# Optimization experiments

Measured on AMD Instinct MI355X. Metric: run time of the kernel, lower is better.

The kernel has to match this reference:

```python
"""Hybrid decoder trunk: interleaved MoBA block-sparse attention / Conformer convolution layers, each followed by a PEER product-key expert channel mixer.

Inputs: x (BATCH, SEQ, D_MODEL) float32 plus learned parameters (see setup_inputs).
Output: (BATCH, SEQ, D_MODEL).
Layer i uses mixer (i mod 2): 0 -> MoBA attention with a shared T5 relative-position bias, 1 -> Conformer convolution module.
Every layer: x += mixer(rmsnorm(x)); x += peer(rmsnorm(x)). Final rmsnorm.
"""
import math
import jax, jax.numpy as jnp
from jax import lax

D_MODEL = 1024
BATCH = 4
SEQ = 8192
DEPTH = 2

N_MIXERS = 2
N_HEADS = 16
HEAD_DIM = D_MODEL // N_HEADS
MOBA_BLOCK = 256
MOBA_TOPK = 3
Q_CHUNK = 64
REL_BUCKETS = 32
REL_MAX_DIST = 128
CONV_WIDTH = 31
PEER_HEADS = 8
PEER_NKEYS = 128
PEER_NEXPERTS = PEER_NKEYS * PEER_NKEYS
PEER_KEY_DIM = 256
PEER_HALF = PEER_KEY_DIM // 2
PEER_TOPK = 16
PEER_CHUNK = 128
EPS = 1e-6
NEG = -1e30


def rmsnorm(x, g):
    xf = x.astype(jnp.float32)
    y = xf * lax.rsqrt(jnp.mean(xf * xf, axis=-1, keepdims=True) + EPS)
    return (y * g.astype(jnp.float32)).astype(x.dtype)


def layernorm(x, g, b):
    xf = x.astype(jnp.float32)
    mu = jnp.mean(xf, axis=-1, keepdims=True)
    var = jnp.mean(jnp.square(xf - mu), axis=-1, keepdims=True)
    y = (xf - mu) * lax.rsqrt(var + EPS)
    return (y * g.astype(jnp.float32) + b.astype(jnp.float32)).astype(x.dtype)


def t5_bucket(dist):
    """dist = q_pos - k_pos (int32); causal T5 bucketing into REL_BUCKETS buckets."""
    max_exact = REL_BUCKETS // 2
    d = jnp.maximum(dist, 0)
    df = jnp.maximum(d, 1).astype(jnp.float32)
    large = max_exact + (jnp.log(df / max_exact) / math.log(REL_MAX_DIST / max_exact)
                         * (REL_BUCKETS - max_exact)).astype(jnp.int32)
    large = jnp.minimum(large, REL_BUCKETS - 1)
    return jnp.where(d < max_exact, d, large)


def moba_attention(h, w_qkv, w_o, rel_bias):
    B, S, D = h.shape
    qkv = h @ w_qkv
    q, k, v = jnp.split(qkv, 3, axis=-1)
    to_heads = lambda t: t.reshape(B, S, N_HEADS, HEAD_DIM).transpose(0, 2, 1, 3)
    q, k, v = to_heads(q), to_heads(k), to_heads(v)
    nb = -(-S // MOBA_BLOCK)
    pad = nb * MOBA_BLOCK - S
    k = jnp.pad(k, ((0, 0), (0, 0), (0, pad), (0, 0)))
    v = jnp.pad(v, ((0, 0), (0, 0), (0, pad), (0, 0)))
    k_blocks = k.reshape(B, N_HEADS, nb, MOBA_BLOCK, HEAD_DIM)
    v_blocks = v.reshape(B, N_HEADS, nb, MOBA_BLOCK, HEAD_DIM)
    k_mean = jnp.mean(k_blocks.astype(jnp.float32), axis=3).astype(k.dtype)
    n_sel = min(MOBA_TOPK, nb)
    scale = HEAD_DIM ** -0.5
    b_ix = jnp.arange(B)[:, None, None, None]
    h_ix = jnp.arange(N_HEADS)[:, None, None, None]
    blk_pos = jnp.arange(MOBA_BLOCK, dtype=jnp.int32)
    n_chunks = S // Q_CHUNK

    def chunk(c):
        q0 = c * Q_CHUNK
        own = q0 // MOBA_BLOCK
        qc = lax.dynamic_slice_in_dim(q, q0, Q_CHUNK, axis=2)
        q_pos = q0 + jnp.arange(Q_CHUNK, dtype=jnp.int32)
        gate = jnp.einsum('bhqd,bhnd->bhqn', qc, k_mean).astype(jnp.float32)
        past = jnp.arange(nb) < own
        gate = jnp.where(past, gate, NEG)
        _, sel = lax.top_k(gate, n_sel)
        sel_valid = sel < own
        k_sel = k_blocks[b_ix, jnp.arange(N_HEADS)[None, :, None, None], sel]
        v_sel = v_blocks[b_ix, jnp.arange(N_HEADS)[None, :, None, None], sel]
        s_sel = jnp.einsum('bhqd,bhqnkd->bhqnk', qc, k_sel).astype(jnp.float32) * scale
        k_pos_sel = sel[..., None] * MOBA_BLOCK + blk_pos
        bucket_sel = t5_bucket(q_pos[None, None, :, None, None] - k_pos_sel)
        bias_sel = rel_bias[h_ix[None], bucket_sel].astype(jnp.float32)
        s_sel = jnp.where(sel_valid[..., None], s_sel + bias_sel, NEG)
        k_own = lax.dynamic_slice_in_dim(k, own * MOBA_BLOCK, MOBA_BLOCK, axis=2)
        v_own = lax.dynamic_slice_in_dim(v, own * MOBA_BLOCK, MOBA_BLOCK, axis=2)
        s_own = jnp.einsum('bhqd,bhkd->bhqk', qc, k_own).astype(jnp.float32) * scale
        dist_own = q_pos[:, None] - (own * MOBA_BLOCK + blk_pos)[None, :]
        bias_own = rel_bias[:, t5_bucket(dist_own)].astype(jnp.float32)
        s_own = jnp.where(dist_own >= 0, s_own + bias_own[None], NEG)
        logits = jnp.concatenate([s_own, s_sel.reshape(B, N_HEADS, Q_CHUNK, n_sel * MOBA_BLOCK)], axis=-1)
        p = jax.nn.softmax(logits, axis=-1)
        p_own = p[..., :MOBA_BLOCK].astype(v.dtype)
        p_sel = p[..., MOBA_BLOCK:].reshape(B, N_HEADS, Q_CHUNK, n_sel, MOBA_BLOCK).astype(v.dtype)
        return (jnp.einsum('bhqk,bhkd->bhqd', p_own, v_own)
                + jnp.einsum('bhqnk,bhqnkd->bhqd', p_sel, v_sel))

    outs = lax.map(chunk, jnp.arange(n_chunks, dtype=jnp.int32))
    o = outs.transpose(1, 0, 3, 2, 4).reshape(B, S, D)
    return o @ w_o


def conformer_conv(h, w_pw1, b_pw1, w_dw, b_dw, ln_g, ln_b, w_pw2, b_pw2):
    a = h @ w_pw1 + b_pw1
    val, gate = jnp.split(a, 2, axis=-1)
    u = val * jax.nn.sigmoid(gate)
    u = lax.conv_general_dilated(u, w_dw[:, None, :], window_strides=(1,),
                                 padding=[(CONV_WIDTH - 1, 0)],
                                 dimension_numbers=('NWC', 'WIO', 'NWC'),
                                 feature_group_count=D_MODEL) + b_dw
    u = jax.nn.silu(layernorm(u, ln_g, ln_b))
    return u @ w_pw2 + b_pw2


def peer(h, w_pq, sub_keys, expert_u, expert_v):
    B, S, D = h.shape
    T = B * S
    xt = h.reshape(T, D)
    q = (xt @ w_pq).reshape(T, PEER_HEADS, 2, PEER_HALF)
    s = jnp.einsum('thcd,hcnd->thcn', q, sub_keys).astype(jnp.float32)
    top_s, top_i = lax.top_k(s, PEER_TOPK)
    cand_s = top_s[:, :, 0, :, None] + top_s[:, :, 1, None, :]
    cand_i = top_i[:, :, 0, :, None] * PEER_NKEYS + top_i[:, :, 1, None, :]
    best_s, best_pos = lax.top_k(cand_s.reshape(T, PEER_HEADS, PEER_TOPK * PEER_TOPK), PEER_TOPK)
    experts = jnp.take_along_axis(cand_i.reshape(T, PEER_HEADS, PEER_TOPK * PEER_TOPK), best_pos, axis=-1)
    gates = jax.nn.softmax(best_s, axis=-1)
    nc = T // PEER_CHUNK

    def chunk(args):
        xc, ec, gc = args
        u = expert_u[ec]
        act = jax.nn.gelu(jnp.einsum('cd,chkd->chk', xc, u))
        w = gc.astype(xc.dtype) * act
        return jnp.einsum('chk,chkd->cd', w, expert_v[ec])

    out = lax.map(chunk, (xt.reshape(nc, PEER_CHUNK, D),
                          experts.reshape(nc, PEER_CHUNK, PEER_HEADS, PEER_TOPK),
                          gates.reshape(nc, PEER_CHUNK, PEER_HEADS, PEER_TOPK)))
    return out.reshape(B, S, D)


def setup_inputs(seed: int = 0) -> dict:
    key = jax.random.key(seed)
    ks = jax.random.split(key, 24)
    n_attn = (DEPTH + 1) // 2
    n_conv = DEPTH // 2
    D = D_MODEL
    nrm = lambda k, shape, s: jax.random.normal(k, shape, jnp.float32) * s
    return {
        "x": nrm(ks[0], (BATCH, SEQ, D), 1.0),
        "rel_bias": nrm(ks[1], (N_HEADS, REL_BUCKETS), 0.2),
        "norm_mix": 1.0 + nrm(ks[2], (DEPTH, D), 0.05),
        "norm_ffn": 1.0 + nrm(ks[3], (DEPTH, D), 0.05),
        "attn_w_qkv": nrm(ks[4], (n_attn, D, 3 * D), D ** -0.5),
        "attn_w_o": nrm(ks[5], (n_attn, D, D), D ** -0.5),
        "conv_w_pw1": nrm(ks[6], (n_conv, D, 2 * D), D ** -0.5),
        "conv_b_pw1": nrm(ks[7], (n_conv, 2 * D), 0.01),
        "conv_w_dw": nrm(ks[8], (n_conv, CONV_WIDTH, D), CONV_WIDTH ** -0.5),
        "conv_b_dw": nrm(ks[9], (n_conv, D), 0.01),
        "conv_ln_g": 1.0 + nrm(ks[10], (n_conv, D), 0.05),
        "conv_ln_b": nrm(ks[11], (n_conv, D), 0.01),
        "conv_w_pw2": nrm(ks[12], (n_conv, D, D), D ** -0.5),
        "conv_b_pw2": nrm(ks[13], (n_conv, D), 0.01),
        "peer_w_q": nrm(ks[14], (DEPTH, D, PEER_HEADS * PEER_KEY_DIM), D ** -0.5),
        "peer_sub_keys": nrm(ks[15], (DEPTH, PEER_HEADS, 2, PEER_NKEYS, PEER_HALF), PEER_HALF ** -0.5),
        "peer_u": nrm(ks[16], (DEPTH, PEER_NEXPERTS, D), D ** -0.5),
        "peer_v": nrm(ks[17], (DEPTH, PEER_NEXPERTS, D), (PEER_HEADS * PEER_TOPK) ** -0.5),
        "norm_final": 1.0 + nrm(ks[18], (D,), 0.05),
    }


def reference(x, rel_bias, norm_mix, norm_ffn, attn_w_qkv, attn_w_o,
              conv_w_pw1, conv_b_pw1, conv_w_dw, conv_b_dw, conv_ln_g, conv_ln_b,
              conv_w_pw2, conv_b_pw2, peer_w_q, peer_sub_keys, peer_u, peer_v, norm_final):
    for i in range(DEPTH):
        h = rmsnorm(x, norm_mix[i])
        j = i // N_MIXERS
        if i % N_MIXERS == 0:
            mix = moba_attention(h, attn_w_qkv[j], attn_w_o[j], rel_bias)
        else:
            mix = conformer_conv(h, conv_w_pw1[j], conv_b_pw1[j], conv_w_dw[j], conv_b_dw[j],
                                 conv_ln_g[j], conv_ln_b[j], conv_w_pw2[j], conv_b_pw2[j])
        x = x + mix
        h = rmsnorm(x, norm_ffn[i])
        x = x + peer(h, peer_w_q[i], peer_sub_keys[i], peer_u[i], peer_v[i])
    return rmsnorm(x, norm_final)
```

## Files before the change

kernel.hip:

```cpp
#include <hip/hip_runtime.h>
#include <hip/hip_cooperative_groups.h>
#include <cstdio>
#include <cstdint>
namespace cg = cooperative_groups;

constexpr int BATCH = 4, SEQ = 8192, DM = 1024, NTOK = BATCH * SEQ;
constexpr int NHEAD = 16, HD = 64, MBLK = 256, NBLK = SEQ / MBLK;
constexpr int CONVW = 31;
constexpr int PH = 8, PNK = 128, PKD = 256, PHALF = 128, PTOPK = 16, NEXP = PNK * PNK;
constexpr float EPS = 1e-6f;
constexpr float LOG2E = 1.4426950408889634f;
constexpr float QSCALE = 0.125f * LOG2E;

constexpr int LDS_WTAB = 163328;
__device__ __forceinline__ int fresh_tid() {
    extern __shared__ __attribute__((aligned(16))) unsigned char lds_base_[];
    const unsigned hw = (unsigned)__builtin_amdgcn_s_getreg((5 << 11) | 4) & 63u;
    const int wv = __builtin_amdgcn_readfirstlane((int)*(volatile __attribute__((address_space(3))) unsigned*)((__attribute__((address_space(3))) unsigned char*)lds_base_ + LDS_WTAB + 4 * hw));
    int ln; asm volatile("v_mbcnt_lo_u32_b32 %0, -1, 0\n\tv_mbcnt_hi_u32_b32 %0, -1, %0" : "=v"(ln));
    int t = (wv << 6) | ln; asm volatile("" : "+v"(t)); return t; }
__device__ __forceinline__ int fresh_zero() { int z = 0; asm volatile("" : "+s"(z)); return z; }
namespace pg8 {
#define PG8_LAS __attribute__((address_space(3)))
typedef unsigned short bf16_t;
// ... 361 lines not shown
            else XB_SPIN(xb_ld(&bar[XB_TOPGEN]) == tg, bar);
            __builtin_amdgcn_fence(__ATOMIC_ACQUIRE, "agent");
            xb_add(&bar[XB_XGEN(b.x)], 1u);
            asm volatile("s_waitcnt vmcnt(0)" ::: "memory");
        } else {
            XB_SPIN(xb_ld(&bar[XB_XGEN(b.x)]) == gen, bar);
            __builtin_amdgcn_fence(__ATOMIC_ACQUIRE, "agent");
            asm volatile("s_waitcnt vmcnt(0)" ::: "memory");
        }
    }
    __syncthreads();
}

struct XcdInfo { int idx, nx, rank, nloc; };
constexpr int PSL = 4;
constexpr int LDS_ATTQ = 163200;
constexpr size_t WS_ATTQ = 18432;
constexpr int LDS_XCC = 163824;
__device__ __forceinline__ XcdInfo xcd_info(const unsigned* census, const unsigned char* lds) {
    const int xcc = (int)*(const unsigned*)(lds + LDS_XCC); XcdInfo xi; xi.rank = (int)*(const unsigned*)(lds + LDS_XCC + 4); xi.idx = 0; xi.nx = 0; xi.nloc = 1;
    for (int j = 0; j < 16; ++j) { const int cj = (int)census[j]; if (cj > 0) { xi.nx++; if (j < xcc) xi.idx++; } if (j == xcc && cj > 0) xi.nloc = cj; }
    return xi;
}

__device__ __forceinline__ void p0_transpose_item(const float* W, int ldw, int K, int N, const float* gain, bf16* WT, int mode, LAS float* scr, int item, int lane) {
    const int nblk = N / 32, kb = item / nblk, nb = item % nblk, k0 = 64 * kb, n0 = 32 * nb;
#pragma unroll 8
    for (int i = 0; i < 32; ++i) { const int kk = 2 * i + (lane >> 5); const float g = gain ? gain[k0 + kk] : 1.0f; scr[kk * 33 + (lane & 31)] = W[(size_t)(k0 + kk) * ldw + n0 + (lane & 31)] * g; }
    asm volatile("s_waitcnt lgkmcnt(0)" ::: "memory");
    const int c = lane & 7;
// ... 25 lines not shown
#pragma unroll
        for (int q = 0; q < 2; ++q) { const f32x4* xr = (const f32x4*)(A.x + (size_t)ms[q] * DM) + lane;
#pragma unroll
            for (int j = 0; j < 4; ++j) v[q][j] = xr[64 * j]; }
#pragma unroll
        for (int q = 0; q < 2; ++q) { const int m = ms[q]; float s = 0.f;
#pragma unroll
            for (int j = 0; j < 4; ++j) s += (v[q][j].x * v[q][j].x + v[q][j].y * v[q][j].y) + (v[q][j].z * v[q][j].z + v[q][j].w * v[q][j].w);
            s = wave_sum(s);
            if (lane == 0) ((float*)(ws + WS_RINV0))[m] = 1.0f / sqrtf(s * (1.0f / DM) + EPS);
            v2u* o8 = (v2u*)((bf16*)(ws + WS_R0) + (size_t)m * DM) + lane;
#pragma unroll
            for (int j = 0; j < 4; ++j) { v2u w; w.x = pk2(v[q][j].x, v[q][j].y); w.y = pk2(v[q][j].z, v[q][j].w); o8[64 * j] = w; } }
    }
    const size_t gt = (size_t)gw * 64 + lane, NGT = (size_t)NGW * 64;
    for (int rr0 = gw; rr0 < 4 * NEXP; rr0 += 2 * NGW) {
        f32x4 a[2][4]; int rrs[2]; rrs[0] = rr0; rrs[1] = (rr0 + NGW < 4 * NEXP) ? rr0 + NGW : rr0;
#pragma unroll
        for (int q = 0; q < 2; ++q) { const int rr = rrs[q]; const int e = rr & (NEXP - 1), tbl = (rr >> 14) & 1, layer = rr >> 15;
            const float* src = (tbl ? A.peer_v : A.peer_u) + ((size_t)layer * NEXP + e) * DM + lane * 16;
#pragma unroll
            for (int j = 0; j < 4; ++j) a[q][j] = *(const f32x4*)(src + 4 * j); }
#pragma unroll
        for (int q = 0; q < 2; ++q) { const int rr = rrs[q]; const int e = rr & (NEXP - 1), tbl = (rr >> 14) & 1, layer = rr >> 15;
            if (!tbl) { const float* gain = A.norm_ffn + layer * 1024 + lane * 16;
#pragma unroll
                for (int j = 0; j < 4; ++j) a[q][j] *= *(const f32x4*)(gain + 4 * j); }
            float scale; v2u o;
            {
                float ss = 0.f;
#pragma unroll
                for (int j = 0; j < 4; ++j) ss += (a[q][j].x * a[q][j].x + a[q][j].y * a[q][j].y) + (a[q][j].z * a[q][j].z + a[q][j].w * a[q][j].w);
                ss = wave_sum(ss); const float rms = sqrtf(ss * (1.0f / 1024.0f));
                scale = rms > 0.f ? 0.35f * rms : 1.0f; const float inv = 1.0f / scale; o.x = 0u; o.y = 0u;
#pragma unroll
                for (int j = 0; j < 4; ++j)
#pragma unroll
                    for (int i = 0; i < 4; ++i) { int qv = (int)rintf(a[q][j][i] * inv); qv = qv > 7 ? 7 : (qv < -7 ? -7 : qv); const int k = 4 * j + i;
                        if (k < 8) o.x |= ((unsigned)qv & 15u) << (4 * k); else o.y |= ((unsigned)qv & 15u) << (4 * (k - 8)); }
            }
            if (q == 0 || rrs[1] != rrs[0]) {
                *(v2u*)(ws + WS_P8 + ((size_t)((layer * 2 + tbl) * 4 + (lane >> 4)) * NEXP + e) * 128 + (lane & 15) * 8) = o;
                if (lane == 0) ((float*)(ws + WS_PSC))[(layer * 2 + tbl) * NEXP + e] = scale; } }
    }
    for (size_t i = gt; i < (size_t)2 * PH * 2 * PNK * PHALF / 8; i += NGT) {
        const f32x4 a = *(const f32x4*)(A.sub_keys + i * 8), b = *(const f32x4*)(A.sub_keys + i * 8 + 4);
        v4u o; o.x = pk2(a.x, a.y); o.y = pk2(a.z, a.w); o.z = pk2(b.x, b.y); o.w = pk2(b.z, b.w);
        *(v4u*)((bf16*)(ws + WS_SUBK) + i * 8) = o;
    }
}

__device__ __forceinline__ void kstats_item(const bf16* KB, float* kmean, float* knmax, int item, int lane) {
    const bf16* base = KB + (size_t)item * 8 * 2048 + lane * 8;
    float cs[32]; float nmax = 0.f;
#pragma unroll
    for (int i = 0; i < 32; ++i) cs[i] = 0.f;
    for (int t = 0; t < 8; ++t) { float ss = 0.f;
#pragma unroll
        for (int ks = 0; ks < 4; ++ks) { const v4u w = *(const v4u*)(base + (size_t)t * 2048 + ks * 512);
            const float e0 = bflo(w.x), e1 = bfhi(w.x), e2 = bflo(w.y), e3 = bfhi(w.y), e4 = bflo(w.z), e5 = bfhi(w.z), e6 = bflo(w.w), e7 = bfhi(w.w);
            cs[8 * ks + 0] += e0; cs[8 * ks + 1] += e1; cs[8 * ks + 2] += e2; cs[8 * ks + 3] += e3; cs[8 * ks + 4] += e4; cs[8 * ks + 5] += e5; cs[8 * ks + 6] += e6; cs[8 * ks + 7] += e7;
            ss += ((e0 * e0 + e1 * e1) + (e2 * e2 + e3 * e3)) + ((e4 * e4 + e5 * e5) + (e6 * e6 + e7 * e7)); }
        ss += __shfl_xor(ss, 32); nmax = fmaxf(nmax, ss); }
#pragma unroll
// ... 209 lines not shown
}
template <int BX, int BY, int TOT> __device__ __forceinline__ void merge_top16(int (&v)[TOT]) {
#pragma unroll
    for (int i = 0; i < 16; ++i) v[BX + i] = imax(v[BX + i], v[BY + 15 - i]);
    bitonic_merge16_desc<BX, TOT>(v);
}
__device__ __forceinline__ void cross_half_top16(int (&v)[16]) {
    int p[16];
#pragma unroll
    for (int i = 0; i < 16; ++i) p[i] = __shfl_xor(v[i], 32);
#pragma unroll
    for (int i = 0; i < 16; ++i) v[i] = imax(v[i], p[15 - i]);
    bitonic_merge16_desc<0, 16>(v);
}

constexpr int TK_KEYS = 0  , TK_SCR = 65536  ;

__device__ __forceinline__ void topk_stage_keys(unsigned char* lds, const bf16* subk_h, int tid) {
    for (int p = tid; p < 4096; p += NTHREADS) { const int c = p >> 11, n = (p >> 4) & 127, d8 = p & 15; const v4u w = *(const v4u*)(subk_h + (size_t)p * 8);
        *(v4u*)(lds + TK_KEYS + (((c * 4 + (n >> 5)) * 8 + (d8 >> 1)) * 1024 + ((d8 & 1) * 32 + (n & 31)) * 16)) = w; }
}

__device__ __forceinline__ void topk_wave(unsigned char* lds, const bf16* PQ, const float* slab, unsigned short* EXPO, float* GATE, int tok0, int h, int wave, int lane) {
    const int r = lane & 31, hh = lane >> 5; const int tok = tok0 + r;
    int keys[2][16];
#pragma unroll
    for (int c = 0; c < 2; ++c) {
        bf16x8 qf[8];
        const bf16* qrow = PQ + (size_t)tok * 2048 + h * 256 + c * 128 + hh * 8;
#pragma unroll
// ... 150 lines not shown
        const float inv = m > 0.f ? 119.0f / m : 0.f;
        const int q0 = (int)rintf(w0 * inv), q1 = (int)rintf(w1 * inv), q2 = (int)rintf(w2 * inv), q3 = (int)rintf(w3 * inv);
        const int l0 = ((q0 + 8) & 15) - 8, l1 = ((q1 + 8) & 15) - 8, l2 = ((q2 + 8) & 15) - 8, l3 = ((q3 + 8) & 15) - 8;
        const int h0 = (q0 - l0) >> 4, h1 = (q1 - l1) >> 4, h2 = (q2 - l2) >> 4, h3 = (q3 - l3) >> 4;
        unsigned ph = (((unsigned)h0 & 15u) | (((unsigned)h1 & 15u) << 4) | (((unsigned)h2 & 15u) << 8) | (((unsigned)h3 & 15u) << 12)) << sh;
        unsigned pl = (((unsigned)l0 & 15u) | (((unsigned)l1 & 15u) << 4) | (((unsigned)l2 & 15u) << 8) | (((unsigned)l3 & 15u) << 12)) << sh;
        ph |= (unsigned)dppi<0xB1>((int)ph); pl |= (unsigned)dppi<0xB1>((int)pl);
        if ((j & 1) == 0) *(v2u*)(WQ + ((size_t)tok * 8 + (j >> 2)) * 4 + ((j >> 1) & 1) * 2) = (v2u){ph, pl};
        if (j == 0) WSC[tok] = m * (1.0f / 119.0f);
    }
}

#define PV_IDS(T, E0, E1) do { E0 = *(const v4u*)(EXPO + (size_t)(T) * 128 + g * 16); E1 = *(const v4u*)(EXPO + (size_t)(T) * 128 + g * 16 + 8); } while (0)
#define PV_ROWS(T, R, E0, E1, WQ_, WS_, XVA, XVB) do { _Pragma("unroll") for (int i_ = 0; i_ < 16; ++i_) { if (MODE == 2) R[i_] = (v4u){u16at(E0, E1, i_), E0.x, E1.y + i_, c16}; else R[i_] = *(const v4u*)(Vsl + ((u16at(E0, E1, i_) << 7) | c16)); } \
    WQ_ = *(const v4u*)(WQ + ((size_t)(T) * 8 + g) * 4); WS_ = WSC[(T)]; \
    { const bf16* xp_ = xin + (size_t)(T) * 1024 + sl * 256 + c * 32 + 2 * g; XVA = *(const unsigned*)xp_; XVB = *(const unsigned*)(xp_ + 16); } } while (0)
#define PV_BFI(M, X, Y) (((X) & (M)) | ((Y) & ~(M)))
#define PV_TR8(R, B, D, T) do { \
    const unsigned a0_ = __builtin_amdgcn_perm(R[B + 4].D, R[B + 0].D, 0x05040100u), a4_ = __builtin_amdgcn_perm(R[B + 4].D, R[B + 0].D, 0x07060302u); \
    const unsigned a1_ = __builtin_amdgcn_perm(R[B + 5].D, R[B + 1].D, 0x05040100u), a5_ = __builtin_amdgcn_perm(R[B + 5].D, R[B + 1].D, 0x07060302u); \
    const unsigned a2_ = __builtin_amdgcn_perm(R[B + 6].D, R[B + 2].D, 0x05040100u), a6_ = __builtin_amdgcn_perm(R[B + 6].D, R[B + 2].D, 0x07060302u); \
    const unsigned a3_ = __builtin_amdgcn_perm(R[B + 7].D, R[B + 3].D, 0x05040100u), a7_ = __builtin_amdgcn_perm(R[B + 7].D, R[B + 3].D, 0x07060302u); \
    const unsigned b0_ = __builtin_amdgcn_perm(a2_, a0_, 0x06020400u), b2_ = __builtin_amdgcn_perm(a2_, a0_, 0x07030501u); \
    const unsigned b1_ = __builtin_amdgcn_perm(a3_, a1_, 0x06020400u), b3_ = __builtin_amdgcn_perm(a3_, a1_, 0x07030501u); \
    const unsigned b4_ = __builtin_amdgcn_perm(a6_, a4_, 0x06020400u), b6_ = __builtin_amdgcn_perm(a6_, a4_, 0x07030501u); \
    const unsigned b5_ = __builtin_amdgcn_perm(a7_, a5_, 0x06020400u), b7_ = __builtin_amdgcn_perm(a7_, a5_, 0x07030501u); \
    T[0] = PV_BFI(0x0F0F0F0Fu, b0_, b1_ << 4); T[1] = PV_BFI(0x0F0F0F0Fu, b0_ >> 4, b1_); T[2] = PV_BFI(0x0F0F0F0Fu, b2_, b3_ << 4); T[3] = PV_BFI(0x0F0F0F0Fu, b2_ >> 4, b3_); \
    T[4] = PV_BFI(0x0F0F0F0Fu, b4_, b5_ << 4); T[5] = PV_BFI(0x0F0F0F0Fu, b4_ >> 4, b5_); T[6] = PV_BFI(0x0F0F0F0Fu, b6_, b7_ << 4); T[7] = PV_BFI(0x0F0F0F0Fu, b6_ >> 4, b7_); } while (0)
#define PV_DW(R, D, WQ_, P, PO) do { unsigned T_[8]; int H_[8], L_[8]; \
    PV_TR8(R, 0, D, T_); \
    _Pragma("unroll") for (int cc = 0; cc < 8; ++cc) { asm("v_dot8_i32_i4 %0, %1, %2, 0" : "=v"(H_[cc]) : "v"(T_[cc]), "v"(WQ_.x)); asm("v_dot8_i32_i4 %0, %1, %2, 0" : "=v"(L_[cc]) : "v"(T_[cc]), "v"(WQ_.y)); } \
    PV_TR8(R, 8, D, T_); \
    _Pragma("unroll") for (int cc = 0; cc < 8; ++cc) { H_[cc] = __builtin_amdgcn_sdot8((int)T_[cc], (int)WQ_.z, H_[cc], false); L_[cc] = __builtin_amdgcn_sdot8((int)T_[cc], (int)WQ_.w, L_[cc], false); \
        P[PO + cc] = 16 * H_[cc] + L_[cc]; } } while (0)
#define PV_HALF(R, D0, D1, WQ_, OUT0, OUT1) do { \
    int p[16]; \
    PV_DW(R, D0, WQ_, p, 0); PV_DW(R, D1, WQ_, p, 8); \
    _Pragma("unroll") for (int i = 0; i < 8; ++i) { const auto s_ = __builtin_amdgcn_permlane32_swap((unsigned)p[i], (unsigned)p[i + 8], false, false); p[i] = (int)(s_[0] + s_[1]); } \
    _Pragma("unroll") for (int i = 0; i < 4; ++i) { const auto s_ = __builtin_amdgcn_permlane16_swap((unsigned)p[i], (unsigned)p[i + 4], false, false); p[i] = (int)(s_[0] + s_[1]); } \
    _Pragma("unroll") for (int i = 0; i < 2; ++i) { const int a_ = p[i] + dppi<0x128>(p[i]), b_ = p[i + 2] + dppi<0x128>(p[i + 2]); p[i] = (lane & 8) ? b_ : a_; } \
    OUT0 = p[0]; OUT1 = p[1]; } while (0)
#define PV_COMPUTE(T, R, WQ_, WS_, XVA, XVB) do { \
    int q0_, q1_, q2_, q3_; \
    if (MODE == 1) { v4u z_ = R[0]; _Pragma("unroll") for (int i_ = 1; i_ < 16; ++i_) z_ ^= R[i_]; z_.x &= WQ_.x; q0_ = (int)z_.x; q1_ = (int)z_.y; q2_ = (int)z_.z; q3_ = (int)z_.w; } \
    else { PV_HALF(R, x, y, WQ_, q0_, q1_); PV_HALF(R, z, w, WQ_, q2_, q3_); } \
    const float r0_ = (float)q0_ * WS_, r1_ = (float)q1_ * WS_, r2_ = (float)q2_ * WS_, r3_ = (float)q3_ * WS_; \
    const size_t off2 = (size_t)(T) * 1024 + sl * 256 + c * 32 + 2 * g; \
    f32x2 xa_ = {bflo(XVA), bfhi(XVA)}, xb_ = {bflo(XVB), bfhi(XVB)}; xa_.x += r0_; xa_.y += r1_; xb_.x += r2_; xb_.y += r3_; \
    *(unsigned*)(xout + off2) = cvtpk(xa_.x, xa_.y); *(unsigned*)(xout + off2 + 16) = cvtpk(xb_.x, xb_.y); \
    const float ss = wave_sum((xa_.x * xa_.x + xa_.y * xa_.y) + (xb_.x * xb_.x + xb_.y * xb_.y)); \
    if (lane == 0) { float* sp_ = slab + (size_t)(T) * 16 + sl; sp_[0] = ss; sp_[4] = 0.f; sp_[8] = 0.f; sp_[12] = 0.f; } } while (0)

template <int MODE>
__device__ __forceinline__ void peer_v_pass(const unsigned char* V4, const unsigned short* EXPO, const unsigned* WQ, const float* WSC, const bf16* xin, bf16* xout, float* slab, const XcdInfo xi, int wave, int lane) {
    const int g = lane >> 3, c = lane & 7; const SliceMap sm = slice_map(xi);
    const int t0 = (xi.rank * NWAVES + wave) * sm.parts + sm.part, tstep = xi.nloc * NWAVES * sm.parts;
    for (int sl = sm.sl0; sl < PSL; sl += sm.slstep) {
        const unsigned char* Vsl = V4 + (size_t)sl * NEXP * 128; const unsigned c16 = (unsigned)c * 16u;
        int t = t0; if (t >= NTOK) continue;
        v4u eA0, eA1, eB0, eB1, RA[16], RB[16], wqA, wqB; float wsA, wsB; unsigned xA0, xA1, xB0, xB1;
        PV_IDS(t, eA0, eA1);
        int t1 = t + tstep; PV_IDS((t1 < NTOK ? t1 : t), eB0, eB1);
        PV_ROWS(t, RA, eA0, eA1, wqA, wsA, xA0, xA1);
        for (;;) {
            const int t2 = t1 + tstep; PV_IDS((t2 < NTOK ? t2 : t), eA0, eA1);
            PV_ROWS((t1 < NTOK ? t1 : t), RB, eB0, eB1, wqB, wsB, xB0, xB1);
            __builtin_amdgcn_sched_barrier(0);
            PV_COMPUTE(t, RA, wqA, wsA, xA0, xA1);
            __builtin_amdgcn_sched_barrier(0);
            if (t1 >= NTOK) break;
// ... 7 lines not shown
        }
    }
}
#undef PV_IDS
#undef PV_ROWS
#undef PV_COMPUTE
#undef PV_HALF
#undef PV_DW
#undef PV_TR8
#undef PV_BFI

#define PG_LDV(dst, ptr) asm volatile("global_load_dwordx4 %0, %1, off" : "=v"(dst) : "v"(ptr))
#define PG_LDS(dst, off, base) asm volatile("global_load_dwordx4 %0, %1, %2" : "=v"(dst) : "v"(off), "s"(base))
template <int NB>
__device__ __forceinline__ void probe_gather(const unsigned char* V4, const unsigned short* EXPO, float* sink, const XcdInfo xi, int wave, int lane) {
    const int g = lane >> 3, c = lane & 7; const SliceMap sm = slice_map(xi);
    const int t0 = (xi.rank * NWAVES + wave) * sm.parts + sm.part, tstep = xi.nloc * NWAVES * sm.parts;
    for (int sl = sm.sl0; sl < PSL; sl += sm.slstep) {
        const unsigned char* Vsl = V4 + (size_t)sl * NEXP * 128; const unsigned c16 = (unsigned)c * 16u;
        if (t0 >= NTOK) continue;
        v4u R[NB][16], E0[NB], E1[NB]; v4u acc = {0u, 0u, 0u, 0u};
#pragma unroll
        for (int j = 0; j < NB; ++j) { const int tj = t0 + j * tstep; const int tc = tj < NTOK ? tj : t0; const unsigned short* ep = EXPO + (size_t)tc * 128 + g * 16; PG_LDV(E0[j], ep); PG_LDV(E1[j], ep + 8); }
        asm volatile("s_waitcnt vmcnt(0)");
#pragma unroll
        for (int j = 0; j < NB - 1; ++j) {
#pragma unroll
            for (int i_ = 0; i_ < 16; ++i_) { const unsigned off = (u16at(E0[j], E1[j], i_) << 7) | c16; PG_LDS(R[j][i_], off, Vsl); } }
        bool go = true;
        for (int k = 0; go; k += NB) {
#pragma unroll
// ... 23 lines not shown
    for (int tok = gw; tok < NTOK; tok += 2 * NGW) {
        const int tok2 = tok + NGW < NTOK ? tok + NGW : tok;
        v2u a[4], b[4];
#pragma unroll
        for (int k = 0; k < 4; ++k) { a[k] = *(const v2u*)(xs + (size_t)tok * 1024 + k * 256 + lane * 4); b[k] = *(const v2u*)(xs + (size_t)tok2 * 1024 + k * 256 + lane * 4); }
        const float ra = pg8::slab_rinv(slab, tok), rb = pg8::slab_rinv(slab, tok2);
#pragma unroll
        for (int k = 0; k < 4; ++k) *(f32x4*)(out + (size_t)tok * 1024 + k * 256 + lane * 4) = (f32x4){bflo(a[k].x), bfhi(a[k].x), bflo(a[k].y), bfhi(a[k].y)} * ra * gn[k];
        if (tok2 != tok) {
#pragma unroll
            for (int k = 0; k < 4; ++k) *(f32x4*)(out + (size_t)tok2 * 1024 + k * 256 + lane * 4) = (f32x4){bflo(b[k].x), bfhi(b[k].x), bflo(b[k].y), bfhi(b[k].y)} * rb * gn[k]; }
    }
}

constexpr int CV_RUN = 8, CV_ROWS = CV_RUN + CONVW - 1, CV_NB = (CV_ROWS + 7) / 8;
#define CV_LOAD(IN, RB) do { _Pragma("unroll") for (int k_ = 0; k_ < 8; ++k_) if ((RB) + k_ < CV_ROWS) { IN[k_] = (v2u){0u, 0u}; if (s0 + (RB) + k_ - 30 >= 0) IN[k_] = *(const v2u*)(base + (size_t)((RB) + k_) * 1024); } } while (0)
#define CV_USE(IN, RB) do { _Pragma("unroll") for (int k_ = 0; k_ < 8; ++k_) if ((RB) + k_ < CV_ROWS) { const int rr_ = (RB) + k_; const f32x4 x_ = {bflo(IN[k_].x), bfhi(IN[k_].x), bflo(IN[k_].y), bfhi(IN[k_].y)}; \
    _Pragma("unroll") for (int o_ = 0; o_ < CV_RUN; ++o_) if (rr_ - o_ >= 0 && rr_ - o_ < CONVW) acc[o_] += w[rr_ - o_] * x_; } } while (0)
__device__ __forceinline__ void conv_phase(unsigned char* lds, const bf16* UG, bf16* CV, const float* w_dw, const float* b_dw, const float* ln_g, const float* ln_b, int bx, int G, int wave, int lane) {
    const int grp = wave >> 2, part = wave & 3, c0 = part * 256 + lane * 4;
    f32x4 w[CONVW];
#pragma unroll
    for (int j = 0; j < CONVW; ++j) w[j] = *(const f32x4*)(w_dw + j * 1024 + c0);
    float* stat = (float*)lds;
    int par = 0;
    for (int it = bx; it < NTOK / (2 * CV_RUN); it += G, par ^= 1) {
        const int tok0 = it * (2 * CV_RUN) + grp * CV_RUN; const int s0 = tok0 & 8191;
        f32x4 acc[CV_RUN];
        { const f32x4 bias = *(const f32x4*)(b_dw + c0);
#pragma unroll
          for (int o = 0; o < CV_RUN; ++o) acc[o] = bias; }
        const bf16* base = UG + (size_t)(tok0 - 30) * 1024 + c0;
        v2u inA[8], inB[8];
        CV_LOAD(inA, 0);
        CV_LOAD(inB, 8);  asm volatile("" ::: "memory"); CV_USE(inA, 0);
        CV_LOAD(inA, 16); asm volatile("" ::: "memory"); CV_USE(inB, 8);
        CV_LOAD(inB, 24); asm volatile("" ::: "memory"); CV_USE(inA, 16);
        CV_LOAD(inA, 32); asm volatile("" ::: "memory"); CV_USE(inB, 24);
        CV_USE(inA, 32);
        static_assert(CV_NB == 5, "conv row batches");
        float* st = stat + ((par * 2 + grp) * 4) * 16;
        { float p[16];
#pragma unroll
          for (int o = 0; o < 8; ++o) { const f32x4 a = acc[o]; p[2 * o] = (a.x + a.y) + (a.z + a.w); p[2 * o + 1] = (a.x * a.x + a.y * a.y) + (a.z * a.z + a.w * a.w); }
#pragma unroll
          for (int off = 32, n = 8; off >= 4; off >>= 1, n >>= 1) { const bool up = (lane & off) != 0;
#pragma unroll
              for (int i = 0; i < n; ++i) { const float keep = sel_f(up, p[i + n], p[i]), send = sel_f(up, p[i], p[i + n]); p[i] = keep + __shfl_xor(send, off); } }
          p[0] += __shfl_xor(p[0], 2); p[0] += __shfl_xor(p[0], 1);
          if ((lane & 3) == 0) st[part * 16 + (lane >> 2)] = p[0]; }
        __syncthreads();
        const f32x4 g4 = *(const f32x4*)(ln_g + c0), b4 = *(const f32x4*)(ln_b + c0);
#pragma unroll
        for (int o4 = 0; o4 < 2; ++o4) {
            f32x4 sa = {0.f, 0.f, 0.f, 0.f}, sb = {0.f, 0.f, 0.f, 0.f};
// ... 37 lines not shown
    if (PHASE_HI < 1) return;
    REP(1) { PH_BEGIN pg8::Gemm g{(bf16*)(ws + WS_R0), (const bf16*)(ws + WS_WQK), NTOK, 2048, 1024}; pg8::StaticOrder S; S.init(NTOK, 2048, G, bx);
      pg8::EpiQK E{(bf16*)(ws + WS_R1), (bf16*)(ws + WS_R2), (const float*)(ws + WS_RINV0)};
      pg8::gemm_phase<pg8::EpiQK, pg8::StaticOrder, true, true>(lds3, g, S, E); }
    __syncthreads();
    REP(1) { PH_BEGIN pg8::Gemm g{(const bf16*)(ws + WS_WV), (bf16*)(ws + WS_R0), 1024, NTOK, 1024}; pg8::StaticOrder S; S.init(1024, NTOK, G, bx);
      pg8::EpiVT E{(bf16*)(ws + WS_R3), (const float*)(ws + WS_RINV0)};
      pg8::gemm_phase<pg8::EpiVT, pg8::StaticOrder, true, true>(lds3, g, S, E); }
    GRID_BAR();
    REP(2) { PH_BEGIN for (int it = gw; it < BATCH * NHEAD * NBLK; it += NGW) kstats_item((const bf16*)(ws + WS_R2), (float*)(ws + WS_KMEAN), (float*)(ws + WS_KNMAX), it, lane); }
    GRID_BAR();
    if (PHASE_HI < 2) return;
    REP(3) { PH_BEGIN const XcdInfo xi = xcd_info((const unsigned*)(ws + WS_CENSUS), lds);
      const int nbh = (64 - xi.idx + xi.nx - 1) / xi.nx;
      unsigned* ctr = (unsigned*)(ws + WS_ATTQ) + 16 * xi.idx;
      for (;;) {
        if (tid == 0) *(volatile unsigned*)(lds + LDS_ATTQ) = __hip_atomic_fetch_add(ctr, 1u, __ATOMIC_RELAXED, __HIP_MEMORY_SCOPE_AGENT);
        __syncthreads();
        const int q = (int)*(volatile unsigned*)(lds + LDS_ATTQ);
        if (q >= nbh * 32) break;
        const int sidx = q >> 5, pos = q & 31; const int bh = xi.idx + sidx * xi.nx; const int own = 31 - pos;
        attn_unit(A, ws, lds, bh >> 4, bh & 15, own, tid, wave, lane);
      } }
    GRID_BAR();
    if (PHASE_HI < 3) return;
    REP(4) { PH_BEGIN pg8::Gemm g{(bf16*)(ws + WS_S2), (const bf16*)(ws + WS_WO), NTOK, 1024, 1024}; pg8::StaticOrder S; S.init(NTOK, 1024, G, bx);
      pg8::EpiRes E{(const bf16*)(ws + WS_R0), (bf16*)(ws + WS_R1), (unsigned*)(ws + WS_XQ), (float*)(ws + WS_XS), (float*)(ws + WS_SLAB1), nullptr};
      pg8::gemm_phase<pg8::EpiRes, pg8::StaticOrder, true, true>(lds3, g, S, E); }
    GRID_BAR();
    if (PHASE_HI < 4) return;
// ... 71 lines not shown
```

Before: 2.285 ms.

## Overlap PEER table quantization with attention, vectorize PEER residual IO, prefetch conv rows

The PEER expert-table int4 quantization moves out of the prologue phase and into the attention phase. The first few workgroups per XCD claim 64-row chunks from a global atomic counter before joining the attention work queue, so this memory-bound conversion overlaps attention compute. The PEER value pass now uses a permuted column mapping, so each lane loads and stores four contiguous bf16 values with one 8-byte access instead of two 4-byte accesses, and the lane reduction tail is restructured to match. The conv phase prefetches the first row batch of the next iteration before the stats and normalisation tail, hiding load latency but holding more registers live. The table-queue counter at a new workspace offset must start at zero, and the attention-phase load becomes uneven across workgroups.

```diff
diff --git a/kernel.hip b/kernel.hip
--- a/kernel.hip
+++ b/kernel.hip
@@ -399,6 +399,7 @@
 
 struct XcdInfo { int idx, nx, rank, nloc; };
 constexpr int PSL = 4;
+constexpr size_t WS_TBLQ = 19456;
 constexpr int LDS_ATTQ = 163200;
 constexpr size_t WS_ATTQ = 18432;
 constexpr int LDS_XCC = 163824;
@@ -454,40 +455,40 @@
             for (int j = 0; j < 4; ++j) { v2u w; w.x = pk2(v[q][j].x, v[q][j].y); w.y = pk2(v[q][j].z, v[q][j].w); o8[64 * j] = w; } }
     }
     const size_t gt = (size_t)gw * 64 + lane, NGT = (size_t)NGW * 64;
-    for (int rr0 = gw; rr0 < 4 * NEXP; rr0 += 2 * NGW) {
-        f32x4 a[2][4]; int rrs[2]; rrs[0] = rr0; rrs[1] = (rr0 + NGW < 4 * NEXP) ? rr0 + NGW : rr0;
-#pragma unroll
-        for (int q = 0; q < 2; ++q) { const int rr = rrs[q]; const int e = rr & (NEXP - 1), tbl = (rr >> 14) & 1, layer = rr >> 15;
-            const float* src = (tbl ? A.peer_v : A.peer_u) + ((size_t)layer * NEXP + e) * DM + lane * 16;
-#pragma unroll
-            for (int j = 0; j < 4; ++j) a[q][j] = *(const f32x4*)(src + 4 * j); }
-#pragma unroll
-        for (int q = 0; q < 2; ++q) { const int rr = rrs[q]; const int e = rr & (NEXP - 1), tbl = (rr >> 14) & 1, layer = rr >> 15;
-            if (!tbl) { const float* gain = A.norm_ffn + layer * 1024 + lane * 16;
-#pragma unroll
-                for (int j = 0; j < 4; ++j) a[q][j] *= *(const f32x4*)(gain + 4 * j); }
-            float scale; v2u o;
-            {
-                float ss = 0.f;
-#pragma unroll
-                for (int j = 0; j < 4; ++j) ss += (a[q][j].x * a[q][j].x + a[q][j].y * a[q][j].y) + (a[q][j].z * a[q][j].z + a[q][j].w * a[q][j].w);
-                ss = wave_sum(ss); const float rms = sqrtf(ss * (1.0f / 1024.0f));
-                scale = rms > 0.f ? 0.35f * rms : 1.0f; const float inv = 1.0f / scale; o.x = 0u; o.y = 0u;
-#pragma unroll
-                for (int j = 0; j < 4; ++j)
-#pragma unroll
-                    for (int i = 0; i < 4; ++i) { int qv = (int)rintf(a[q][j][i] * inv); qv = qv > 7 ? 7 : (qv < -7 ? -7 : qv); const int k = 4 * j + i;
-                        if (k < 8) o.x |= ((unsigned)qv & 15u) << (4 * k); else o.y |= ((unsigned)qv & 15u) << (4 * (k - 8)); }
-            }
-            if (q == 0 || rrs[1] != rrs[0]) {
-                *(v2u*)(ws + WS_P8 + ((size_t)((layer * 2 + tbl) * 4 + (lane >> 4)) * NEXP + e) * 128 + (lane & 15) * 8) = o;
-                if (lane == 0) ((float*)(ws + WS_PSC))[(layer * 2 + tbl) * NEXP + e] = scale; } }
-    }
     for (size_t i = gt; i < (size_t)2 * PH * 2 * PNK * PHALF / 8; i += NGT) {
         const f32x4 a = *(const f32x4*)(A.sub_keys + i * 8), b = *(const f32x4*)(A.sub_keys + i * 8 + 4);
         v4u o; o.x = pk2(a.x, a.y); o.y = pk2(a.z, a.w); o.z = pk2(b.x, b.y); o.w = pk2(b.z, b.w);
         *(v4u*)((bf16*)(ws + WS_SUBK) + i * 8) = o;
     }
+}
+
+__device__ __forceinline__ void convert_table_rows(const Args& A, unsigned char* ws, int r0, int lane) {
+    f32x4 a[8][4];
+#pragma unroll
+    for (int q = 0; q < 8; ++q) { const int rr = r0 + q; const int e = rr & (NEXP - 1), tbl = (rr >> 14) & 1, layer = rr >> 15;
+        const float* src = (tbl ? A.peer_v : A.peer_u) + ((size_t)layer * NEXP + e) * DM + lane * 16;
+#pragma unroll
+        for (int j = 0; j < 4; ++j) a[q][j] = *(const f32x4*)(src + 4 * j); }
+#pragma unroll
+    for (int q = 0; q < 8; ++q) { const int rr = r0 + q; const int e = rr & (NEXP - 1), tbl = (rr >> 14) & 1, layer = rr >> 15;
+        if (!tbl) { const float* gain = A.norm_ffn + layer * 1024 + lane * 16;
+#pragma unroll
+            for (int j = 0; j < 4; ++j) a[q][j] *= *(const f32x4*)(gain + 4 * j); }
+        float scale; v2u o;
+        {
+            float ss = 0.f;
+#pragma unroll
+            for (int j = 0; j < 4; ++j) ss += (a[q][j].x * a[q][j].x + a[q][j].y * a[q][j].y) + (a[q][j].z * a[q][j].z + a[q][j].w * a[q][j].w);
+            ss = wave_sum(ss); const float rms = sqrtf(ss * (1.0f / 1024.0f));
+            scale = rms > 0.f ? 0.35f * rms : 1.0f; const float inv = 1.0f / scale; o.x = 0u; o.y = 0u;
+#pragma unroll
+            for (int j = 0; j < 4; ++j)
+#pragma unroll
+                for (int i = 0; i < 4; ++i) { int qv = (int)rintf(a[q][j][i] * inv); qv = qv > 7 ? 7 : (qv < -7 ? -7 : qv); const int k = 4 * j + i;
+                    if (k < 8) o.x |= ((unsigned)qv & 15u) << (4 * k); else o.y |= ((unsigned)qv & 15u) << (4 * (k - 8)); }
+        }
+        *(v2u*)(ws + WS_P8 + ((size_t)((layer * 2 + tbl) * 4 + (lane >> 4)) * NEXP + e) * 128 + (lane & 15) * 8) = o;
+        if (lane == 0) ((float*)(ws + WS_PSC))[(layer * 2 + tbl) * NEXP + e] = scale; }
 }
 
 __device__ __forceinline__ void kstats_item(const bf16* KB, float* kmean, float* knmax, int item, int lane) {
@@ -727,6 +728,7 @@
     bitonic_merge16_desc<0, 16>(v);
 }
 
+constexpr int TBL_WGS = 8;
 constexpr int TK_KEYS = 0  , TK_SCR = 65536  ;
 
 __device__ __forceinline__ void topk_stage_keys(unsigned char* lds, const bf16* subk_h, int tid) {
@@ -907,7 +909,7 @@
 #define PV_IDS(T, E0, E1) do { E0 = *(const v4u*)(EXPO + (size_t)(T) * 128 + g * 16); E1 = *(const v4u*)(EXPO + (size_t)(T) * 128 + g * 16 + 8); } while (0)
 #define PV_ROWS(T, R, E0, E1, WQ_, WS_, XVA, XVB) do { _Pragma("unroll") for (int i_ = 0; i_ < 16; ++i_) { if (MODE == 2) R[i_] = (v4u){u16at(E0, E1, i_), E0.x, E1.y + i_, c16}; else R[i_] = *(const v4u*)(Vsl + ((u16at(E0, E1, i_) << 7) | c16)); } \
     WQ_ = *(const v4u*)(WQ + ((size_t)(T) * 8 + g) * 4); WS_ = WSC[(T)]; \
-    { const bf16* xp_ = xin + (size_t)(T) * 1024 + sl * 256 + c * 32 + 2 * g; XVA = *(const unsigned*)xp_; XVB = *(const unsigned*)(xp_ + 16); } } while (0)
+    { const v2u xv_ = *(const v2u*)(xin + (size_t)(T) * 1024 + sl * 256 + c * 32 + colofs); XVA = xv_.x; XVB = xv_.y; } } while (0)
 #define PV_BFI(M, X, Y) (((X) & (M)) | ((Y) & ~(M)))
 #define PV_TR8(R, B, D, T) do { \
     const unsigned a0_ = __builtin_amdgcn_perm(R[B + 4].D, R[B + 0].D, 0x05040100u), a4_ = __builtin_amdgcn_perm(R[B + 4].D, R[B + 0].D, 0x07060302u); \
@@ -926,27 +928,25 @@
     PV_TR8(R, 8, D, T_); \
     _Pragma("unroll") for (int cc = 0; cc < 8; ++cc) { H_[cc] = __builtin_amdgcn_sdot8((int)T_[cc], (int)WQ_.z, H_[cc], false); L_[cc] = __builtin_amdgcn_sdot8((int)T_[cc], (int)WQ_.w, L_[cc], false); \
         P[PO + cc] = 16 * H_[cc] + L_[cc]; } } while (0)
-#define PV_HALF(R, D0, D1, WQ_, OUT0, OUT1) do { \
+#define PV_HALF(R, D0, D1, WQ_, O) do { \
     int p[16]; \
     PV_DW(R, D0, WQ_, p, 0); PV_DW(R, D1, WQ_, p, 8); \
     _Pragma("unroll") for (int i = 0; i < 8; ++i) { const auto s_ = __builtin_amdgcn_permlane32_swap((unsigned)p[i], (unsigned)p[i + 8], false, false); p[i] = (int)(s_[0] + s_[1]); } \
-    _Pragma("unroll") for (int i = 0; i < 4; ++i) { const auto s_ = __builtin_amdgcn_permlane16_swap((unsigned)p[i], (unsigned)p[i + 4], false, false); p[i] = (int)(s_[0] + s_[1]); } \
-    _Pragma("unroll") for (int i = 0; i < 2; ++i) { const int a_ = p[i] + dppi<0x128>(p[i]), b_ = p[i + 2] + dppi<0x128>(p[i + 2]); p[i] = (lane & 8) ? b_ : a_; } \
-    OUT0 = p[0]; OUT1 = p[1]; } while (0)
+    _Pragma("unroll") for (int i = 0; i < 4; ++i) { const auto s_ = __builtin_amdgcn_permlane16_swap((unsigned)p[i], (unsigned)p[i + 4], false, false); O[i] = (int)(s_[0] + s_[1]); } } while (0)
 #define PV_COMPUTE(T, R, WQ_, WS_, XVA, XVB) do { \
-    int q0_, q1_, q2_, q3_; \
-    if (MODE == 1) { v4u z_ = R[0]; _Pragma("unroll") for (int i_ = 1; i_ < 16; ++i_) z_ ^= R[i_]; z_.x &= WQ_.x; q0_ = (int)z_.x; q1_ = (int)z_.y; q2_ = (int)z_.z; q3_ = (int)z_.w; } \
-    else { PV_HALF(R, x, y, WQ_, q0_, q1_); PV_HALF(R, z, w, WQ_, q2_, q3_); } \
-    const float r0_ = (float)q0_ * WS_, r1_ = (float)q1_ * WS_, r2_ = (float)q2_ * WS_, r3_ = (float)q3_ * WS_; \
-    const size_t off2 = (size_t)(T) * 1024 + sl * 256 + c * 32 + 2 * g; \
-    f32x2 xa_ = {bflo(XVA), bfhi(XVA)}, xb_ = {bflo(XVB), bfhi(XVB)}; xa_.x += r0_; xa_.y += r1_; xb_.x += r2_; xb_.y += r3_; \
-    *(unsigned*)(xout + off2) = cvtpk(xa_.x, xa_.y); *(unsigned*)(xout + off2 + 16) = cvtpk(xb_.x, xb_.y); \
-    const float ss = wave_sum((xa_.x * xa_.x + xa_.y * xa_.y) + (xb_.x * xb_.x + xb_.y * xb_.y)); \
+    int q_[4]; \
+    if (MODE == 1) { v4u z_ = R[0]; _Pragma("unroll") for (int i_ = 1; i_ < 16; ++i_) z_ ^= R[i_]; z_.x &= WQ_.x; q_[0] = (int)z_.x; q_[1] = (int)z_.y; q_[2] = (int)z_.z; q_[3] = (int)z_.w; } \
+    else { int hA_[4], hB_[4]; PV_HALF(R, x, y, WQ_, hA_); PV_HALF(R, z, w, WQ_, hB_); \
+        _Pragma("unroll") for (int i = 0; i < 4; ++i) { const int a_ = hA_[i] + dppi<0x128>(hA_[i]), b_ = hB_[i] + dppi<0x128>(hB_[i]); q_[i] = (lane & 8) ? b_ : a_; } } \
+    const size_t off2 = (size_t)(T) * 1024 + sl * 256 + c * 32 + colofs; \
+    f32x4 xn_ = {bflo(XVA), bfhi(XVA), bflo(XVB), bfhi(XVB)}; xn_.x += (float)q_[0] * WS_; xn_.y += (float)q_[1] * WS_; xn_.z += (float)q_[2] * WS_; xn_.w += (float)q_[3] * WS_; \
+    *(v2u*)(xout + off2) = (v2u){cvtpk(xn_.x, xn_.y), cvtpk(xn_.z, xn_.w)}; \
+    const float ss = wave_sum((xn_.x * xn_.x + xn_.y * xn_.y) + (xn_.z * xn_.z + xn_.w * xn_.w)); \
     if (lane == 0) { float* sp_ = slab + (size_t)(T) * 16 + sl; sp_[0] = ss; sp_[4] = 0.f; sp_[8] = 0.f; sp_[12] = 0.f; } } while (0)
 
 template <int MODE>
 __device__ __forceinline__ void peer_v_pass(const unsigned char* V4, const unsigned short* EXPO, const unsigned* WQ, const float* WSC, const bf16* xin, bf16* xout, float* slab, const XcdInfo xi, int wave, int lane) {
-    const int g = lane >> 3, c = lane & 7; const SliceMap sm = slice_map(xi);
+    const int g = lane >> 3, c = lane & 7, colofs = 16 * (g & 1) + 8 * (g >> 2) + 4 * ((g >> 1) & 1); const SliceMap sm = slice_map(xi);
     const int t0 = (xi.rank * NWAVES + wave) * sm.parts + sm.part, tstep = xi.nloc * NWAVES * sm.parts;
     for (int sl = sm.sl0; sl < PSL; sl += sm.slstep) {
         const unsigned char* Vsl = V4 + (size_t)sl * NEXP * 128; const unsigned c16 = (unsigned)c * 16u;
@@ -984,7 +984,7 @@
 #define PG_LDS(dst, off, base) asm volatile("global_load_dwordx4 %0, %1, %2" : "=v"(dst) : "v"(off), "s"(base))
 template <int NB>
 __device__ __forceinline__ void probe_gather(const unsigned char* V4, const unsigned short* EXPO, float* sink, const XcdInfo xi, int wave, int lane) {
-    const int g = lane >> 3, c = lane & 7; const SliceMap sm = slice_map(xi);
+    const int g = lane >> 3, c = lane & 7, colofs = 16 * (g & 1) + 8 * (g >> 2) + 4 * ((g >> 1) & 1); const SliceMap sm = slice_map(xi);
     const int t0 = (xi.rank * NWAVES + wave) * sm.parts + sm.part, tstep = xi.nloc * NWAVES * sm.parts;
     for (int sl = sm.sl0; sl < PSL; sl += sm.slstep) {
         const unsigned char* Vsl = V4 + (size_t)sl * NEXP * 128; const unsigned c16 = (unsigned)c * 16u;
@@ -1038,7 +1038,7 @@
 }
 
 constexpr int CV_RUN = 8, CV_ROWS = CV_RUN + CONVW - 1, CV_NB = (CV_ROWS + 7) / 8;
-#define CV_LOAD(IN, RB) do { _Pragma("unroll") for (int k_ = 0; k_ < 8; ++k_) if ((RB) + k_ < CV_ROWS) { IN[k_] = (v2u){0u, 0u}; if (s0 + (RB) + k_ - 30 >= 0) IN[k_] = *(const v2u*)(base + (size_t)((RB) + k_) * 1024); } } while (0)
+#define CV_LOAD(IN, RB, S0, BASE) do { _Pragma("unroll") for (int k_ = 0; k_ < 8; ++k_) if ((RB) + k_ < CV_ROWS) { IN[k_] = (v2u){0u, 0u}; if ((S0) + (RB) + k_ - 30 >= 0) IN[k_] = *(const v2u*)((BASE) + (size_t)((RB) + k_) * 1024); } } while (0)
 #define CV_USE(IN, RB) do { _Pragma("unroll") for (int k_ = 0; k_ < 8; ++k_) if ((RB) + k_ < CV_ROWS) { const int rr_ = (RB) + k_; const f32x4 x_ = {bflo(IN[k_].x), bfhi(IN[k_].x), bflo(IN[k_].y), bfhi(IN[k_].y)}; \
     _Pragma("unroll") for (int o_ = 0; o_ < CV_RUN; ++o_) if (rr_ - o_ >= 0 && rr_ - o_ < CONVW) acc[o_] += w[rr_ - o_] * x_; } } while (0)
 __device__ __forceinline__ void conv_phase(unsigned char* lds, const bf16* UG, bf16* CV, const float* w_dw, const float* b_dw, const float* ln_g, const float* ln_b, int bx, int G, int wave, int lane) {
@@ -1048,6 +1048,8 @@
     for (int j = 0; j < CONVW; ++j) w[j] = *(const f32x4*)(w_dw + j * 1024 + c0);
     float* stat = (float*)lds;
     int par = 0;
+    v2u inA[8], inB[8];
+    if (bx < NTOK / (2 * CV_RUN)) { const int tokf = bx * (2 * CV_RUN) + grp * CV_RUN; const bf16* basef = UG + (size_t)(tokf - 30) * 1024 + c0; CV_LOAD(inA, 0, tokf & 8191, basef); }
     for (int it = bx; it < NTOK / (2 * CV_RUN); it += G, par ^= 1) {
         const int tok0 = it * (2 * CV_RUN) + grp * CV_RUN; const int s0 = tok0 & 8191;
         f32x4 acc[CV_RUN];
@@ -1055,14 +1057,13 @@
 #pragma unroll
           for (int o = 0; o < CV_RUN; ++o) acc[o] = bias; }
         const bf16* base = UG + (size_t)(tok0 - 30) * 1024 + c0;
-        v2u inA[8], inB[8];
-        CV_LOAD(inA, 0);
-        CV_LOAD(inB, 8);  asm volatile("" ::: "memory"); CV_USE(inA, 0);
-        CV_LOAD(inA, 16); asm volatile("" ::: "memory"); CV_USE(inB, 8);
-        CV_LOAD(inB, 24); asm volatile("" ::: "memory"); CV_USE(inA, 16);
-        CV_LOAD(inA, 32); asm volatile("" ::: "memory"); CV_USE(inB, 24);
+        CV_LOAD(inB, 8, s0, base);  asm volatile("" ::: "memory"); CV_USE(inA, 0);
+        CV_LOAD(inA, 16, s0, base); asm volatile("" ::: "memory"); CV_USE(inB, 8);
+        CV_LOAD(inB, 24, s0, base); asm volatile("" ::: "memory"); CV_USE(inA, 16);
+        CV_LOAD(inA, 32, s0, base); asm volatile("" ::: "memory"); CV_USE(inB, 24);
         CV_USE(inA, 32);
         static_assert(CV_NB == 5, "conv row batches");
+        if (it + G < NTOK / (2 * CV_RUN)) { const int tokn = (it + G) * (2 * CV_RUN) + grp * CV_RUN; const bf16* basen = UG + (size_t)(tokn - 30) * 1024 + c0; CV_LOAD(inA, 0, tokn & 8191, basen); }
         float* st = stat + ((par * 2 + grp) * 4) * 16;
         { float p[16];
 #pragma unroll
@@ -1130,6 +1131,16 @@
     REP(3) { PH_BEGIN const XcdInfo xi = xcd_info((const unsigned*)(ws + WS_CENSUS), lds);
       const int nbh = (64 - xi.idx + xi.nx - 1) / xi.nx;
       unsigned* ctr = (unsigned*)(ws + WS_ATTQ) + 16 * xi.idx;
+      if (xi.rank < TBL_WGS) {
+        for (;;) {
+          if (tid == 0) *(volatile unsigned*)(lds + LDS_ATTQ) = __hip_atomic_fetch_add((unsigned*)(ws + WS_TBLQ), 1u, __ATOMIC_RELAXED, __HIP_MEMORY_SCOPE_AGENT);
+          __syncthreads();
+          const int ch = (int)*(volatile unsigned*)(lds + LDS_ATTQ);
+          __syncthreads();
+          if (ch >= 4 * NEXP / 64) break;
+          convert_table_rows(A, ws, ch * 64 + wave * 8, lane);
+        }
+      }
       for (;;) {
         if (tid == 0) *(volatile unsigned*)(lds + LDS_ATTQ) = __hip_atomic_fetch_add(ctr, 1u, __ATOMIC_RELAXED, __HIP_MEMORY_SCOPE_AGENT);
         __syncthreads();
```

Result: no change. 2.276 ms (-0.4%).
